# Performance work log

Measured on AMD Instinct MI355X. Metric: run time of the kernel, lower is better.

Reference implementation:

```python
"""Interleaved hybrid decoder trunk: DEPTH layers, layer i uses token mixer (i mod 2).
Mixer 0 is an xLSTM mLSTM matrix memory evaluated chunkwise. Mixer 1 is DeepSeek-V3 style
multi-head latent attention with QK-norm. Every layer is wrapped in a Conformer macaron pair
of half-step SwiGLU FFNs:
  x = x + 1/2 FFN1(RMSNorm(x)); x = x + Mixer(RMSNorm(x)); x = x + 1/2 FFN2(RMSNorm(x)).
Inputs : x (BATCH, SEQ, D_MODEL) float32, positions (BATCH, SEQ) int32, per-layer parameters
         stacked along a leading layer axis.
Output : (BATCH, SEQ, D_MODEL) residual stream after DEPTH layers.
"""
import jax, jax.numpy as jnp
from jax import lax

D_MODEL = 2048
BATCH = 1
SEQ = 16384
DEPTH = 2

N_MIXERS = 2
N_MLSTM_LAYERS = (DEPTH + 1) // 2
N_MLA_LAYERS = DEPTH // 2
D_FF = 5632
RMS_EPS = 1e-6

MLSTM_HEADS = 4
MLSTM_DQK = D_MODEL // (2 * MLSTM_HEADS)
MLSTM_DV = D_MODEL // MLSTM_HEADS
MLSTM_CHUNK = 64
MLSTM_SPLITS = [MLSTM_HEADS * MLSTM_DQK,
                2 * MLSTM_HEADS * MLSTM_DQK,
                2 * MLSTM_HEADS * MLSTM_DQK + MLSTM_HEADS * MLSTM_DV,
                2 * MLSTM_HEADS * MLSTM_DQK + 2 * MLSTM_HEADS * MLSTM_DV,
                2 * MLSTM_HEADS * MLSTM_DQK + 2 * MLSTM_HEADS * MLSTM_DV + MLSTM_HEADS]
MLSTM_IN = MLSTM_SPLITS[-1] + MLSTM_HEADS

MLA_HEADS = 16
MLA_Q_RANK = 512
MLA_KV_RANK = 512
MLA_NOPE = 128
MLA_ROPE = 64
MLA_V = 128
MLA_QK = MLA_NOPE + MLA_ROPE
MLA_IN = MLA_Q_RANK + MLA_KV_RANK + MLA_ROPE
ROPE_THETA = 10000.0
Q_BLOCK = 128


def rms_norm(x, g):
    xf = x.astype(jnp.float32)
    y = xf * lax.rsqrt(jnp.mean(xf * xf, axis=-1, keepdims=True) + RMS_EPS)
    return (y * g.astype(jnp.float32)).astype(x.dtype)


def swiglu_ffn(x, w_gate_up, w_down):
    gate, up = jnp.split(x @ w_gate_up, 2, axis=-1)
    return (jax.nn.silu(gate) * up) @ w_down


def mlstm_mixer(x, w_in, gate_bias, head_norm, w_out):
    '''Chunkwise-parallel stabilised mLSTM. x: (B, S, D) -> (B, S, D).'''
    B, S, _ = x.shape
    H, dqk, dv, L = MLSTM_HEADS, MLSTM_DQK, MLSTM_DV, MLSTM_CHUNK
    nc = S // L
    f32 = jnp.float32
    q, k, v, o, ig, fg = jnp.split(x @ w_in, MLSTM_SPLITS, axis=-1)

    def to_chunks(t, d):
        return t.reshape(B, nc, L, H, d).transpose(1, 0, 3, 2, 4).astype(f32)

    def gate_chunks(t):
        return t.astype(f32).reshape(B, nc, L, H).transpose(1, 0, 3, 2)

    qc = to_chunks(q, dqk) * (dqk ** -0.5)
    kc = to_chunks(k, dqk)
    vc = to_chunks(v, dv)
    igc = gate_chunks(ig + gate_bias[0])
    lfc = jax.nn.log_sigmoid(gate_chunks(fg + gate_bias[1]))
    causal = jnp.tril(jnp.ones((L, L), dtype=bool))

    def step(carry, inp):
        C, n, m = carry
        qb, kb, vb, ib, lfb = inp
        b = jnp.cumsum(lfb, axis=-1)
        dmat = jnp.where(causal, b[..., :, None] - b[..., None, :] + ib[..., None, :], -jnp.inf)
        inter = b + m[..., None]
        m_t = jnp.maximum(inter, jnp.max(dmat, axis=-1))
        w = jnp.einsum('bhtd,bhsd->bhts', qb, kb) * jnp.exp(dmat - m_t[..., None])
        a = jnp.exp(inter - m_t)
        num = a[..., None] * jnp.einsum('bhtd,bhvd->bhtv', qb, C) + jnp.einsum('bhts,bhsv->bhtv', w, vb)
        den = a * jnp.einsum('bhtd,bhd->bht', qb, n) + jnp.sum(w, axis=-1)
        h = num / jnp.maximum(jnp.abs(den), jnp.exp(-m_t))[..., None]
        b_last = b[..., -1]
        g = b_last[..., None] - b + ib
        m_new = jnp.maximum(b_last + m, jnp.max(g, axis=-1))
        decay = jnp.exp(b_last + m - m_new)
        wk = jnp.exp(g - m_new[..., None])
        C = decay[..., None, None] * C + jnp.einsum('bhs,bhsv,bhsd->bhvd', wk, vb, kb)
        n = decay[..., None] * n + jnp.einsum('bhs,bhsd->bhd', wk, kb)
        return (C, n, m_new), h

    init = (jnp.zeros((B, H, dv, dqk), f32), jnp.zeros((B, H, dqk), f32), jnp.zeros((B, H), f32))
    _, hc = lax.scan(step, init, (qc, kc, vc, igc, lfc))
    h = hc.transpose(1, 0, 3, 2, 4).reshape(B, S, H, dv)
    h = rms_norm(h, head_norm.reshape(H, dv)).reshape(B, S, H * dv).astype(x.dtype)
    return (jax.nn.sigmoid(o) * h) @ w_out


def apply_rope(t, cos, sin):
    t1, t2 = jnp.split(t.astype(jnp.float32), 2, axis=-1)
    return jnp.concatenate([t1 * cos - t2 * sin, t2 * cos + t1 * sin], axis=-1).astype(t.dtype)


def mla_mixer(x, positions, w_in, q_norm, kv_norm, w_uq, w_ukv, qk_norm, w_out):
    '''Multi-head latent attention, causal, with QK-norm. x: (B, S, D) -> (B, S, D).'''
    B, S, _ = x.shape
    H = MLA_HEADS
    c_q, c_kv, k_rope = jnp.split(x @ w_in, [MLA_Q_RANK, MLA_Q_RANK + MLA_KV_RANK], axis=-1)
    q = (rms_norm(c_q, q_norm) @ w_uq).reshape(B, S, H, MLA_QK)
    kv = (rms_norm(c_kv, kv_norm) @ w_ukv).reshape(B, S, H, MLA_NOPE + MLA_V)
    q_nope, q_rope = jnp.split(q, [MLA_NOPE], axis=-1)
    k_nope, v = jnp.split(kv, [MLA_NOPE], axis=-1)
    q_nope = rms_norm(q_nope, qk_norm[0, :MLA_NOPE])
    q_rope = rms_norm(q_rope, qk_norm[0, MLA_NOPE:])
    k_nope = rms_norm(k_nope, qk_norm[1, :MLA_NOPE])
    k_rope = rms_norm(k_rope, qk_norm[1, MLA_NOPE:])
    freqs = ROPE_THETA ** (-jnp.arange(0, MLA_ROPE, 2, dtype=jnp.float32) / MLA_ROPE)
    ang = positions.astype(jnp.float32)[..., None] * freqs
    cos, sin = jnp.cos(ang), jnp.sin(ang)
    q_rope = apply_rope(q_rope, cos[:, :, None, :], sin[:, :, None, :])
    k_rope = apply_rope(k_rope, cos, sin)
    scale = MLA_QK ** -0.5
    nb = S // Q_BLOCK
    qn_blocks = (q_nope * scale).reshape(B, nb, Q_BLOCK, H, MLA_NOPE).transpose(1, 0, 2, 3, 4)
    qr_blocks = (q_rope * scale).reshape(B, nb, Q_BLOCK, H, MLA_ROPE).transpose(1, 0, 2, 3, 4)
    key_pos = jnp.arange(S)

    def attend(args):
        qn, qr, start = args
        s = (jnp.einsum('bqhd,bkhd->bhqk', qn, k_nope)
             + jnp.einsum('bqhr,bkr->bhqk', qr, k_rope)).astype(jnp.float32)
        qpos = start + jnp.arange(Q_BLOCK)
        s = jnp.where(key_pos[None, :] <= qpos[:, None], s, -jnp.inf)
        p = jax.nn.softmax(s, axis=-1).astype(v.dtype)
        return jnp.einsum('bhqk,bkhd->bqhd', p, v)

    o = lax.map(attend, (qn_blocks, qr_blocks, jnp.arange(nb) * Q_BLOCK))
    o = o.transpose(1, 0, 2, 3, 4).reshape(B, S, H * MLA_V)
    return o @ w_out


def setup_inputs(seed: int = 0) -> dict:
    key = jax.random.key(seed)
    ks = jax.random.split(key, 24)
    f32 = jnp.float32

    def w(k, shape, fan_in):
        return jax.random.normal(k, shape, f32) * (fan_in ** -0.5)

    def gain(k, shape):
        return 1.0 + 0.02 * jax.random.normal(k, shape, f32)

    NM, NA = N_MLSTM_LAYERS, N_MLA_LAYERS
    gate_bias = jnp.stack([0.1 * jax.random.normal(ks[12], (NM, MLSTM_HEADS), f32),
                           3.0 + 0.5 * jax.random.normal(ks[13], (NM, MLSTM_HEADS), f32)], axis=1)
    return {
        'x': jax.random.normal(ks[0], (BATCH, SEQ, D_MODEL), f32),
        'positions': jnp.broadcast_to(jnp.arange(SEQ, dtype=jnp.int32), (BATCH, SEQ)),
        'ffn1_norm': gain(ks[1], (DEPTH, D_MODEL)),
        'ffn1_w_gate_up': w(ks[2], (DEPTH, D_MODEL, 2 * D_FF), D_MODEL),
        'ffn1_w_down': w(ks[3], (DEPTH, D_FF, D_MODEL), D_FF),
        'mix_norm': gain(ks[4], (DEPTH, D_MODEL)),
        'ffn2_norm': gain(ks[5], (DEPTH, D_MODEL)),
        'ffn2_w_gate_up': w(ks[6], (DEPTH, D_MODEL, 2 * D_FF), D_MODEL),
        'ffn2_w_down': w(ks[7], (DEPTH, D_FF, D_MODEL), D_FF),
        'mlstm_w_in': w(ks[8], (NM, D_MODEL, MLSTM_IN), D_MODEL),
        'mlstm_gate_bias': gate_bias,
        'mlstm_head_norm': gain(ks[9], (NM, MLSTM_HEADS * MLSTM_DV)),
        'mlstm_w_out': w(ks[10], (NM, MLSTM_HEADS * MLSTM_DV, D_MODEL), MLSTM_HEADS * MLSTM_DV),
        'mla_w_in': w(ks[14], (NA, D_MODEL, MLA_IN), D_MODEL),
        'mla_q_norm': gain(ks[15], (NA, MLA_Q_RANK)),
        'mla_kv_norm': gain(ks[16], (NA, MLA_KV_RANK)),
        'mla_w_uq': w(ks[17], (NA, MLA_Q_RANK, MLA_HEADS * MLA_QK), MLA_Q_RANK),
        'mla_w_ukv': w(ks[18], (NA, MLA_KV_RANK, MLA_HEADS * (MLA_NOPE + MLA_V)), MLA_KV_RANK),
        'mla_qk_norm': gain(ks[19], (NA, 2, MLA_QK)),
        'mla_w_out': w(ks[20], (NA, MLA_HEADS * MLA_V, D_MODEL), MLA_HEADS * MLA_V),
    }


def reference(x, positions, ffn1_norm, ffn1_w_gate_up, ffn1_w_down, mix_norm,
              ffn2_norm, ffn2_w_gate_up, ffn2_w_down,
              mlstm_w_in, mlstm_gate_bias, mlstm_head_norm, mlstm_w_out,
              mla_w_in, mla_q_norm, mla_kv_norm, mla_w_uq, mla_w_ukv, mla_qk_norm, mla_w_out):
    for i in range(DEPTH):
        x = x + 0.5 * swiglu_ffn(rms_norm(x, ffn1_norm[i]), ffn1_w_gate_up[i], ffn1_w_down[i])
        h = rms_norm(x, mix_norm[i])
        j = i // N_MIXERS
        if i % N_MIXERS == 0:
            y = mlstm_mixer(h, mlstm_w_in[j], mlstm_gate_bias[j], mlstm_head_norm[j], mlstm_w_out[j])
        else:
            y = mla_mixer(h, positions, mla_w_in[j], mla_q_norm[j], mla_kv_norm[j],
                          mla_w_uq[j], mla_w_ukv[j], mla_qk_norm[j], mla_w_out[j])
        x = x + y
        x = x + 0.5 * swiglu_ffn(rms_norm(x, ffn2_norm[i]), ffn2_w_gate_up[i], ffn2_w_down[i])
    return x
```

## Files before the change

kernel.hip:

```cpp
#include <hip/hip_runtime.h>
#include <hip/hip_cooperative_groups.h>
#include <cstdio>
#include <cstdint>
namespace cg = cooperative_groups;

#define LAS __attribute__((address_space(3)))
typedef unsigned short bf16_t;
typedef short bf16x8 __attribute__((ext_vector_type(8)));
typedef short s16x4 __attribute__((ext_vector_type(4)));
typedef float f32x4 __attribute__((ext_vector_type(4)));
typedef float f32x16 __attribute__((ext_vector_type(16)));
typedef unsigned u32x4 __attribute__((ext_vector_type(4)));
typedef unsigned u32x2 __attribute__((ext_vector_type(2)));

constexpr int M = 16384, D = 2048, FF = 5632;
constexpr float EPS = 1e-6f;
constexpr int NWAVES = 8;
constexpr int LDS_BYTES = 147456;
#ifndef REP_ATT
#define REP_ATT 1
#endif
#define REP_MLSTM 1
#define REP_CONV 1
#define REP_GU 1
// ... 362 lines not shown

__device__ __forceinline__ void mlstm_stage_b(bf16_t* DC, float* DN, const float* SC, float* MS, int bid, int nblk, int tid) {
    for (int e4 = bid * 512 + tid; e4 < 131072; e4 += nblk * 512) {
        const int h = __builtin_amdgcn_readfirstlane(e4 >> 15);
        const bool do_n = (e4 & 32767) < 256, do_m = (e4 & 32767) == 0;
        u32x2* p = (u32x2*)DC + e4;
        float* np = DN + (size_t)h * 256 + (e4 & 255);
        float s0 = 0.f, s1 = 0.f, s2 = 0.f, s3 = 0.f, sn = 0.f, m = 0.f;
        u32x2 xa[16]; float na[16];
#pragma unroll
        for (int i = 0; i < 16; ++i) { xa[i] = p[(size_t)i * 131072]; na[i] = do_n ? np[(size_t)i * 1024] : 0.f; }
        for (int c = 0; c < 256; c += 16) {
            u32x2 xb[16]; float nb[16];
            const int cn = (c + 16 < 256) ? c + 16 : c;
#pragma unroll
            for (int i = 0; i < 16; ++i) { xb[i] = p[(size_t)(cn + i) * 131072]; nb[i] = do_n ? np[(size_t)(cn + i) * 1024] : 0.f; }
#pragma unroll
            for (int i = 0; i < 16; ++i) {
                const float blast = SC[((c + i) * 4 + h) * 2], mloc = SC[((c + i) * 4 + h) * 2 + 1];
                const float mn = fmaxf(blast + m, mloc), al = __expf(blast + m - mn), be = __expf(mloc - mn);
                u32x2 w; w.x = pk2(s0, s1); w.y = pk2(s2, s3);
                p[(size_t)(c + i) * 131072] = w;
                if (do_n) np[(size_t)(c + i) * 1024] = sn;
                if (do_m) MS[(c + i) * 4 + h] = m;
                s0 = al * s0 + be * bflo(xa[i].x); s1 = al * s1 + be * bfhi(xa[i].x); s2 = al * s2 + be * bflo(xa[i].y); s3 = al * s3 + be * bfhi(xa[i].y);
                sn = al * sn + be * na[i]; m = mn;
            }
#pragma unroll
            for (int i = 0; i < 16; ++i) { xa[i] = xb[i]; na[i] = nb[i]; }
        }
    }
}

__device__ __forceinline__ void mlstm_stage_c(LAS unsigned char* lds, const bf16_t* QKO, const bf16_t* KVT, const float* G, const float* gbias, const bf16_t* DC, const float* DN,
                                              const float* MS, const float* hnorm, bf16_t* HG, int bid, int nblk, int tid) {
    asm volatile("" : "+v"(tid));
    const int lane = tid & 63, wave = __builtin_amdgcn_readfirstlane(tid >> 6), r32 = lane & 31, hi = lane >> 5;
    LAS float* sB = (LAS float*)lds; LAS float* sI = sB + 64; LAS float* sMt = sB + 128; LAS float* sA = sB + 192; LAS float* sDinv = sB + 256;
    LAS float* sQn = sB + 320;
    LAS float* sSsq = sB + 832;
    LAS unsigned char* sW = lds + 5376;
    for (int u = bid; u < 1024; u += nblk) {
        const int c = u >> 2, h = u & 3, t0 = c * 64;
        if (wave == 0) {
            const float ig = G[(size_t)(t0 + lane) * 8 + h] + gbias[h];
            const float lf = log_sigmoid(G[(size_t)(t0 + lane) * 8 + 4 + h] + gbias[4 + h]);
            const float b = scan_add(lf, lane);
            const float mc = MS[c * 4 + h];
            const float pm = scan_max(ig - b, lane);
            const float mt = b + fmaxf(mc, pm);
            sB[lane] = b; sI[lane] = ig; sMt[lane] = mt; sA[lane] = expf(b + mc - mt);
        }
        { const int t = tid & 63, part = tid >> 6;
          const bf16_t* qp = QKO + (size_t)(t0 + t) * 4096 + h * 256 + part * 32; const float* np = DN + (size_t)(c * 4 + h) * 256 + part * 32;
          float s = 0.f;
#pragma unroll
          for (int j = 0; j < 4; ++j) { const u32x4 qv = *(const u32x4*)(qp + j * 8); const f32x4 n0 = *(const f32x4*)(np + j * 8), n1 = *(const f32x4*)(np + j * 8 + 4);
              s += bflo(qv.x) * n0.x + bfhi(qv.x) * n0.y + bflo(qv.y) * n0.z + bfhi(qv.y) * n0.w + bflo(qv.z) * n1.x + bfhi(qv.z) * n1.y + bflo(qv.w) * n1.z + bfhi(qv.w) * n1.w; }
          sQn[part * 64 + t] = s; }
        __syncthreads();
        if (wave < 4) {
            const int sb = wave >> 1, tb = wave & 1;
            f32x16 acc = f32x16{};
            const bf16_t* kp = QKO + (size_t)(t0 + sb * 32 + r32) * 4096 + 1024 + h * 256 + hi * 8;
            const bf16_t* qp = QKO + (size_t)(t0 + tb * 32 + r32) * 4096 + h * 256 + hi * 8;
#pragma unroll
            for (int ks = 0; ks < 16; ++ks) acc = __builtin_amdgcn_mfma_f32_32x32x16_bf16(*(const bf16x8*)(kp + ks * 16), *(const bf16x8*)(qp + ks * 16), acc, 0, 0, 0);
            const int t = tb * 32 + r32; const float bt = sB[t], mt = sMt[t];
#pragma unroll
            for (int gq = 0; gq < 4; ++gq) { const int s0 = sb * 32 + 8 * gq + 4 * hi; float wv[4];
#pragma unroll
                for (int e = 0; e < 4; ++e) { const int s = s0 + e; wv[e] = (s <= t) ? acc[4 * gq + e] * expf(bt - sB[s] + sI[s] - mt) : 0.f; }
                u32x2 w; w.x = pk2(wv[0], wv[1]); w.y = pk2(wv[2], wv[3]);
                *(LAS u32x2*)(sW + t * 144 + s0 * 2) = w; }
        }
        __syncthreads();
        if (wave == 0) { const int t = lane; float rs = 0.f;
#pragma unroll
            for (int j = 0; j < 8; ++j) { const u32x4 w = *(const LAS u32x4*)(sW + t * 144 + j * 16);
                rs += (bflo(w.x) + bfhi(w.x)) + (bflo(w.y) + bfhi(w.y)) + (bflo(w.z) + bfhi(w.z)) + (bflo(w.w) + bfhi(w.w)); }
            float qn = 0.f;
#pragma unroll
            for (int p = 0; p < 8; ++p) qn += sQn[p * 64 + t];
            const float den = sA[t] * qn + rs;
            sDinv[t] = 1.0f / fmaxf(fabsf(den), expf(-sMt[t])); }
        f32x16 acc[2][2];
#pragma unroll
        for (int a = 0; a < 2; ++a) { acc[a][0] = f32x16{}; acc[a][1] = f32x16{}; }
        { const bf16_t* q0p = QKO + (size_t)(t0 + r32) * 4096 + h * 256 + hi * 8; const bf16_t* q1p = q0p + (size_t)32 * 4096;
          const bf16_t* s0p = DC + ((size_t)((c * 4 + h) * 512 + wave * 64 + r32)) * 256 + hi * 8; const bf16_t* s1p = s0p + 32 * 256;
#pragma unroll
          for (int ks = 0; ks < 16; ++ks) { const bf16x8 b0 = *(const bf16x8*)(q0p + ks * 16), b1 = *(const bf16x8*)(q1p + ks * 16);
              const bf16x8 a0 = *(const bf16x8*)(s0p + ks * 16), a1 = *(const bf16x8*)(s1p + ks * 16);
              acc[0][0] = __builtin_amdgcn_mfma_f32_32x32x16_bf16(a0, b0, acc[0][0], 0, 0, 0); acc[0][1] = __builtin_amdgcn_mfma_f32_32x32x16_bf16(a0, b1, acc[0][1], 0, 0, 0);
              acc[1][0] = __builtin_amdgcn_mfma_f32_32x32x16_bf16(a1, b0, acc[1][0], 0, 0, 0); acc[1][1] = __builtin_amdgcn_mfma_f32_32x32x16_bf16(a1, b1, acc[1][1], 0, 0, 0); } }
        { const float a0 = sA[r32], a1 = sA[32 + r32];
#pragma unroll
          for (int vb = 0; vb < 2; ++vb) { acc[vb][0] *= a0; acc[vb][1] *= a1; } }
        { const bf16_t* v0p = KVT + (size_t)(h * 512 + wave * 64 + r32) * M + t0 + hi * 8; const bf16_t* v1p = v0p + (size_t)32 * M;
#pragma unroll
          for (int ks = 0; ks < 4; ++ks) { const bf16x8 b0 = *(const LAS bf16x8*)(sW + r32 * 144 + ks * 32 + hi * 16), b1 = *(const LAS bf16x8*)(sW + (32 + r32) * 144 + ks * 32 + hi * 16);
              const bf16x8 a0 = *(const bf16x8*)(v0p + ks * 16), a1 = *(const bf16x8*)(v1p + ks * 16);
              acc[0][0] = __builtin_amdgcn_mfma_f32_32x32x16_bf16(a0, b0, acc[0][0], 0, 0, 0); acc[0][1] = __builtin_amdgcn_mfma_f32_32x32x16_bf16(a0, b1, acc[0][1], 0, 0, 0);
              acc[1][0] = __builtin_amdgcn_mfma_f32_32x32x16_bf16(a1, b0, acc[1][0], 0, 0, 0); acc[1][1] = __builtin_amdgcn_mfma_f32_32x32x16_bf16(a1, b1, acc[1][1], 0, 0, 0); } }
        __syncthreads();
#pragma unroll
        for (int tb = 0; tb < 2; ++tb) { const float dinv = sDinv[tb * 32 + r32]; float ss = 0.f;
#pragma unroll
            for (int vb = 0; vb < 2; ++vb) { acc[vb][tb] *= dinv;
#pragma unroll
                for (int r = 0; r < 16; ++r) ss += acc[vb][tb][r] * acc[vb][tb][r]; }
            ss += __shfl_xor(ss, 32);
            if (hi == 0) sSsq[wave * 64 + tb * 32 + r32] = ss; }
        __syncthreads();
#pragma unroll
        for (int tb = 0; tb < 2; ++tb) { const int t = tb * 32 + r32; float tot = 0.f;
#pragma unroll
            for (int w = 0; w < 8; ++w) tot += sSsq[w * 64 + t];
            const float rstd = 1.0f / sqrtf(tot * (1.0f / 512.0f) + EPS);
#pragma unroll
            for (int vb = 0; vb < 2; ++vb)
#pragma unroll
                for (int gq = 0; gq < 4; ++gq) { const int v0 = wave * 64 + vb * 32 + 8 * gq + 4 * hi;
                    const u32x2 ow = *(const u32x2*)(QKO + (size_t)(t0 + t) * 4096 + 2048 + h * 512 + v0);
                    const f32x4 gn = *(const f32x4*)(hnorm + h * 512 + v0);
                    const float o0 = acc[vb][tb][4 * gq] * rstd * gn.x * sigmoidf_(bflo(ow.x)), o1 = acc[vb][tb][4 * gq + 1] * rstd * gn.y * sigmoidf_(bfhi(ow.x));
                    const float o2 = acc[vb][tb][4 * gq + 2] * rstd * gn.z * sigmoidf_(bflo(ow.y)), o3 = acc[vb][tb][4 * gq + 3] * rstd * gn.w * sigmoidf_(bfhi(ow.y));
                    u32x2 w; w.x = pk2(o0, o1); w.y = pk2(o2, o3);
                    *(u32x2*)(HG + (size_t)(t0 + t) * 2048 + h * 512 + v0) = w; } }
        __syncthreads();
    }
}

__device__ __forceinline__ void mla_latent_norm(const float* C, const float* qn, const float* kvn, bf16_t* CQN, bf16_t* CKVN, float* KR) {
    const int tid = opaque_tid(), lane = tid & 63, gw = blockIdx.x * NWAVES + __builtin_amdgcn_readfirstlane(tid >> 6), ngw = gridDim.x * NWAVES;
    for (int m = gw; m < M; m += ngw) {
        KR[(size_t)m * 64 + lane] = C[(size_t)m * 1280 + 1024 + lane];
        const float* cr = C + (size_t)m * 1280 + 4 * lane;
        f32x4 a[2], b[2]; float sa = 0.f, sb = 0.f;
#pragma unroll
        for (int j = 0; j < 2; ++j) { a[j] = *(const f32x4*)(cr + 256 * j); b[j] = *(const f32x4*)(cr + 512 + 256 * j);
            sa += (a[j].x * a[j].x + a[j].y * a[j].y) + (a[j].z * a[j].z + a[j].w * a[j].w); sb += (b[j].x * b[j].x + b[j].y * b[j].y) + (b[j].z * b[j].z + b[j].w * b[j].w); }
        const float ra = 1.0f / sqrtf(wave_sum(sa) * (1.0f / 512.0f) + EPS), rb = 1.0f / sqrtf(wave_sum(sb) * (1.0f / 512.0f) + EPS);
#pragma unroll
        for (int j = 0; j < 2; ++j) { const f32x4 ga = *(const f32x4*)(qn + 4 * lane + 256 * j), gb = *(const f32x4*)(kvn + 4 * lane + 256 * j);
            u32x2 w; w.x = pk2(a[j].x * ra * ga.x, a[j].y * ra * ga.y); w.y = pk2(a[j].z * ra * ga.z, a[j].w * ra * ga.w);
            *(u32x2*)(CQN + (size_t)m * 512 + 4 * lane + 256 * j) = w;
            w.x = pk2(b[j].x * rb * gb.x, b[j].y * rb * gb.y); w.y = pk2(b[j].z * rb * gb.z, b[j].w * rb * gb.w);
            *(u32x2*)(CKVN + (size_t)m * 512 + 4 * lane + 256 * j) = w; }
    }
}
__device__ __forceinline__ void mla_qk_norm_rope(bf16_t* Q, const bf16_t* KVRAW, const float* KR, const int* pos, const float* qkn, bf16_t* KF, LAS unsigned char* lds) {
    const int tid = opaque_tid(), lane = tid & 63, wave = __builtin_amdgcn_readfirstlane(tid >> 6), gw = blockIdx.x * NWAVES + wave, ngw = gridDim.x * NWAVES;
    LAS unsigned short* skr = (LAS unsigned short*)(lds + wave * 512);
    LAS float* scs = (LAS float*)(lds + wave * 512 + 128);
    const float QS = 0.07216878364870322f * 1.4426950408889634f;
    const int i32 = lane & 31;
    const double freq = exp2(-(double)i32 * (13.287712379549449 / 32.0));
    const float gkr = qkn[192 + 128 + lane];
    const int kh = lane >> 2, kp = lane & 3;
    f32x4 gk[8], gq[8], gra[2], grb[2];
#pragma unroll
    for (int e = 0; e < 8; ++e) { gk[e] = *(const f32x4*)(qkn + 192 + kp * 32 + e * 4); gq[e] = *(const f32x4*)(qkn + kp * 32 + e * 4); }
#pragma unroll
    for (int e = 0; e < 2; ++e) { gra[e] = *(const f32x4*)(qkn + 128 + kp * 8 + e * 4); grb[e] = *(const f32x4*)(qkn + 160 + kp * 8 + e * 4); }
    for (int m = gw; m < M; m += ngw) {
        const double ang = (double)pos[m] * freq;
        const double red = ang - 6.283185307179586476925 * rint(ang * 0.15915494309189533577);
        const float sn = sinf((float)red), cs = cosf((float)red);
        scs[lane] = (lane < 32) ? cs : sn;
        { const float x = KR[(size_t)m * 64 + lane]; const float r = 1.0f / sqrtf(wave_sum(x * x) * (1.0f / 64.0f) + EPS);
          const float xn = x * r * gkr; const float pr = __shfl_xor(xn, 32);
          const float kr = (lane < 32) ? (xn * cs - pr * sn) : (xn * cs + pr * sn);
          skr[lane] = (unsigned short)f2bf(kr); }
        { const bf16_t* kp_ = KVRAW + (size_t)m * 4096 + kh * 256 + kp * 32; bf16_t* kf_ = KF + (size_t)m * 3072 + kh * 192;
          u32x4 w[4]; float ss = 0.f;
#pragma unroll
          for (int e = 0; e < 4; ++e) { w[e] = *(const u32x4*)(kp_ + e * 8);
              ss += (bflo(w[e].x) * bflo(w[e].x) + bfhi(w[e].x) * bfhi(w[e].x)) + (bflo(w[e].y) * bflo(w[e].y) + bfhi(w[e].y) * bfhi(w[e].y))
                  + (bflo(w[e].z) * bflo(w[e].z) + bfhi(w[e].z) * bfhi(w[e].z)) + (bflo(w[e].w) * bflo(w[e].w) + bfhi(w[e].w) * bfhi(w[e].w)); }
          ss += __shfl_xor(ss, 1); ss += __shfl_xor(ss, 2);
          const float r3 = 1.0f / sqrtf(ss * (1.0f / 128.0f) + EPS);
#pragma unroll
          for (int e = 0; e < 4; ++e) { const f32x4 g0 = gk[2 * e], g1 = gk[2 * e + 1]; u32x4 o;
              o.x = pk2(bflo(w[e].x) * r3 * g0.x, bfhi(w[e].x) * r3 * g0.y); o.y = pk2(bflo(w[e].y) * r3 * g0.z, bfhi(w[e].y) * r3 * g0.w);
              o.z = pk2(bflo(w[e].z) * r3 * g1.x, bfhi(w[e].z) * r3 * g1.y); o.w = pk2(bflo(w[e].w) * r3 * g1.z, bfhi(w[e].w) * r3 * g1.w);
              *(u32x4*)(kf_ + kp * 32 + e * 8) = o; }
          asm volatile("s_waitcnt lgkmcnt(0)" ::: "memory");
          const u32x4 k0 = *(const LAS u32x4*)(skr + kp * 16), k1 = *(const LAS u32x4*)(skr + kp * 16 + 8);
          *(u32x4*)(kf_ + 128 + kp * 16) = k0; *(u32x4*)(kf_ + 128 + kp * 16 + 8) = k1; }
        { bf16_t* qp_ = Q + (size_t)m * 3072 + kh * 192;
          u32x4 w[4]; float s1 = 0.f;
#pragma unroll
          for (int e = 0; e < 4; ++e) { w[e] = *(const u32x4*)(qp_ + kp * 32 + e * 8);
              s1 += (bflo(w[e].x) * bflo(w[e].x) + bfhi(w[e].x) * bfhi(w[e].x)) + (bflo(w[e].y) * bflo(w[e].y) + bfhi(w[e].y) * bfhi(w[e].y))
                  + (bflo(w[e].z) * bflo(w[e].z) + bfhi(w[e].z) * bfhi(w[e].z)) + (bflo(w[e].w) * bflo(w[e].w) + bfhi(w[e].w) * bfhi(w[e].w)); }
          const u32x4 ra = *(const u32x4*)(qp_ + 128 + kp * 8), rb = *(const u32x4*)(qp_ + 160 + kp * 8);
          const float xa[8] = {bflo(ra.x), bfhi(ra.x), bflo(ra.y), bfhi(ra.y), bflo(ra.z), bfhi(ra.z), bflo(ra.w), bfhi(ra.w)};
          const float xb[8] = {bflo(rb.x), bfhi(rb.x), bflo(rb.y), bfhi(rb.y), bflo(rb.z), bfhi(rb.z), bflo(rb.w), bfhi(rb.w)};
          float s2 = 0.f;
#pragma unroll
          for (int e = 0; e < 8; ++e) s2 += xa[e] * xa[e] + xb[e] * xb[e];
          s1 += __shfl_xor(s1, 1); s1 += __shfl_xor(s1, 2); s2 += __shfl_xor(s2, 1); s2 += __shfl_xor(s2, 2);
          const float r1 = QS / sqrtf(s1 * (1.0f / 128.0f) + EPS), r2 = QS / sqrtf(s2 * (1.0f / 64.0f) + EPS);
#pragma unroll
          for (int e = 0; e < 4; ++e) { const f32x4 g0 = gq[2 * e], g1 = gq[2 * e + 1]; u32x4 o;
              o.x = pk2(bflo(w[e].x) * r1 * g0.x, bfhi(w[e].x) * r1 * g0.y); o.y = pk2(bflo(w[e].y) * r1 * g0.z, bfhi(w[e].y) * r1 * g0.w);
              o.z = pk2(bflo(w[e].z) * r1 * g1.x, bfhi(w[e].z) * r1 * g1.y); o.w = pk2(bflo(w[e].w) * r1 * g1.z, bfhi(w[e].w) * r1 * g1.w);
              *(u32x4*)(qp_ + kp * 32 + e * 8) = o; }
          const f32x4 c0 = *(const LAS f32x4*)(scs + kp * 8), c1 = *(const LAS f32x4*)(scs + kp * 8 + 4), n0 = *(const LAS f32x4*)(scs + 32 + kp * 8), n1 = *(const LAS f32x4*)(scs + 32 + kp * 8 + 4);
          const float cc[8] = {c0.x, c0.y, c0.z, c0.w, c1.x, c1.y, c1.z, c1.w}, nn[8] = {n0.x, n0.y, n0.z, n0.w, n1.x, n1.y, n1.z, n1.w};
          const float ga[8] = {gra[0].x, gra[0].y, gra[0].z, gra[0].w, gra[1].x, gra[1].y, gra[1].z, gra[1].w}, gb[8] = {grb[0].x, grb[0].y, grb[0].z, grb[0].w, grb[1].x, grb[1].y, grb[1].z, grb[1].w};
          float oa[8], ob[8];
#pragma unroll
          for (int e = 0; e < 8; ++e) { const float x1 = xa[e] * r2 * ga[e], x2 = xb[e] * r2 * gb[e]; oa[e] = x1 * cc[e] - x2 * nn[e]; ob[e] = x2 * cc[e] + x1 * nn[e]; }
          u32x4 o1, o2;
          o1.x = pk2(oa[0], oa[1]); o1.y = pk2(oa[2], oa[3]); o1.z = pk2(oa[4], oa[5]); o1.w = pk2(oa[6], oa[7]);
          o2.x = pk2(ob[0], ob[1]); o2.y = pk2(ob[2], ob[3]); o2.z = pk2(ob[4], ob[5]); o2.w = pk2(ob[6], ob[7]);
          *(u32x4*)(qp_ + 128 + kp * 8) = o1; *(u32x4*)(qp_ + 160 + kp * 8) = o2; }
    }
}

namespace att {
constexpr int SHM_V = 16384, SHM_K = 24576, OFF_V = 0, OFF_K = 3 * SHM_V, OFF_WS = OFF_K + 3 * SHM_K;
#define SBAR() __builtin_amdgcn_sched_barrier(0)
__device__ __forceinline__ int v_st(int k, int c) { const int kk = (k & ~0xC) | ((k & 4) << 1) | ((k & 8) >> 1); return ((kk >> 3) * 4 + (c >> 5)) * 512 + ((kk & 7) * 32 + (c & 31)) * 2; }
__device__ __forceinline__ int v_rd_base(int lane) { return ((lane & 3) << 3) | (((lane >> 2) & 3) << 6) | (((lane >> 4) & 1) << 5) | (((lane >> 5) & 1) << 8); }
constexpr int v_rd_off(int d0, int ks, int half) { return d0 * 512 + ks * 4096 + half * 2048; }
__device__ __forceinline__ int crow(int r, int hi) { return (r & 3) + 8 * (r >> 2) + 4 * hi; }
__device__ __forceinline__ unsigned cvtpk(float lo, float hi) { unsigned r; asm volatile("v_cvt_pk_bf16_f32 %0, %1, %2" : "=v"(r) : "v"(lo), "v"(hi)); return r; }
__device__ __forceinline__ void mask_tile(f32x16& p0, f32x16& p1, int dq) {
    const float NEG = -__builtin_inff();
#pragma unroll
    for (int r = 0; r < 16; ++r) { const int c = (r & 3) + 8 * (r >> 2);
        if (dq - c < 0) p0[r] = NEG;
        if (dq - c - 32 < 0) p1[r] = NEG; }
}
__device__ __forceinline__ void partialSM(f32x16& p0, f32x16& p1, float& m_reg, float& alpha) {
    float pmax = p0[0];
#pragma unroll
    for (int r = 1; r < 16; ++r) pmax = fmaxf(pmax, p0[r]);
#pragma unroll
    for (int r = 0; r < 16; ++r) pmax = fmaxf(pmax, p1[r]);
    { auto rr = __builtin_amdgcn_permlane32_swap(__float_as_uint(pmax), __float_as_uint(pmax), false, false);
      pmax = fmaxf(__uint_as_float(rr[0]), __uint_as_float(rr[1])); }
    float mn;
    if (__builtin_expect(__all(pmax - m_reg <= 8.0f), 1)) { mn = m_reg; alpha = 1.f; }
    else { mn = fmaxf(m_reg, pmax); alpha = __builtin_amdgcn_exp2f(m_reg - mn); m_reg = mn; }
#pragma unroll
    for (int r = 0; r < 16; ++r) p0[r] = __builtin_amdgcn_exp2f(p0[r] - mn);
#pragma unroll
    for (int r = 0; r < 16; ++r) p1[r] = __builtin_amdgcn_exp2f(p1[r] - mn);
}
__device__ __forceinline__ void finishSM(f32x16& p0, f32x16& p1, float alpha, float& l_reg, bf16x8& pa0, bf16x8& pa1, bf16x8& pa2, bf16x8& pa3) {
    float ps = 0;
#pragma unroll
    for (int r = 0; r < 16; ++r) ps += p0[r];
#pragma unroll
    for (int r = 0; r < 16; ++r) ps += p1[r];
    { auto rr = __builtin_amdgcn_permlane32_swap(__float_as_uint(ps), __float_as_uint(ps), false, false);
      ps = __uint_as_float(rr[0]) + __uint_as_float(rr[1]); }
    l_reg = l_reg * alpha + ps;
#define PK4(P, B_, OUT) do { unsigned a0 = cvtpk(P[B_+0], P[B_+1]), a1 = cvtpk(P[B_+2], P[B_+3]);                          \
        unsigned b0 = cvtpk(P[B_+4], P[B_+5]), b1 = cvtpk(P[B_+6], P[B_+7]);                                             \
        auto r0 = __builtin_amdgcn_permlane32_swap(a0, b0, false, false); auto r1 = __builtin_amdgcn_permlane32_swap(a1, b1, false, false); \
        u32x4 w = {r0[0], r1[0], r0[1], r1[1]}; OUT = *reinterpret_cast<bf16x8*>(&w); } while (0)
    PK4(p0, 0, pa0); PK4(p0, 8, pa1); PK4(p1, 0, pa2); PK4(p1, 8, pa3);
#undef PK4
}
__device__ __forceinline__ int kswz(int row, int colB) { return row * 384 + (colB ^ (((row >> 1) & 7) << 4)); }
__device__ __forceinline__ void qkt(f32x16& p0, f32x16& p1, const LAS unsigned char* Kb, int r32, int hi, const bf16x8* qr) {
    p0 = f32x16{}; p1 = f32x16{};
    const LAS unsigned char* kb[4];
#pragma unroll
    for (int dd = 0; dd < 4; ++dd) kb[dd] = Kb + kswz(r32, dd * 32 + hi * 16);
#pragma unroll
    for (int d0 = 0; d0 < 12; ++d0) { const LAS unsigned char* a = kb[d0 & 3] + (d0 >> 2) * 128;
        const bf16x8 b0 = *(const LAS bf16x8*)a;
        const bf16x8 b1 = *(const LAS bf16x8*)(a + 32 * 384);
        p0 = __builtin_amdgcn_mfma_f32_32x32x16_bf16(b0, qr[d0], p0, 0, 0, 0);
        p1 = __builtin_amdgcn_mfma_f32_32x32x16_bf16(b1, qr[d0], p1, 0, 0, 0); }
}
__device__ __forceinline__ void pv_tile(f32x16* o, int vb0, bf16x8 pa0, bf16x8 pa1, bf16x8 pa2, bf16x8 pa3) {
#define TRRD(dst, off) asm volatile("ds_read_b64_tr_b16 %0, %1 offset:%2" : "=&v"(dst) : "v"(vb0), "i"(off) : "memory")
#define RD8(S, d0) do { constexpr int b_ = v_rd_off(d0, 0, 0); TRRD(S##l0, b_); TRRD(S##h0, b_ + 2048); TRRD(S##l1, b_ + 4096); TRRD(S##h1, b_ + 6144); \
        TRRD(S##l2, b_ + 8192); TRRD(S##h2, b_ + 10240); TRRD(S##l3, b_ + 12288); TRRD(S##h3, b_ + 14336); } while (0)
#define MM4(S, d0) do { \
        o[d0] = __builtin_amdgcn_mfma_f32_32x32x16_bf16(pa0, (bf16x8){S##l0[0], S##l0[1], S##l0[2], S##l0[3], S##h0[0], S##h0[1], S##h0[2], S##h0[3]}, o[d0], 0, 0, 0); \
        o[d0] = __builtin_amdgcn_mfma_f32_32x32x16_bf16(pa1, (bf16x8){S##l1[0], S##l1[1], S##l1[2], S##l1[3], S##h1[0], S##h1[1], S##h1[2], S##h1[3]}, o[d0], 0, 0, 0); \
        o[d0] = __builtin_amdgcn_mfma_f32_32x32x16_bf16(pa2, (bf16x8){S##l2[0], S##l2[1], S##l2[2], S##l2[3], S##h2[0], S##h2[1], S##h2[2], S##h2[3]}, o[d0], 0, 0, 0); \
        o[d0] = __builtin_amdgcn_mfma_f32_32x32x16_bf16(pa3, (bf16x8){S##l3[0], S##l3[1], S##l3[2], S##l3[3], S##h3[0], S##h3[1], S##h3[2], S##h3[3]}, o[d0], 0, 0, 0); } while (0)
#define WAITL(n) do { asm volatile("s_waitcnt lgkmcnt(" #n ")" ::: "memory"); SBAR(); } while (0)
    s16x4 Al0, Al1, Al2, Al3, Ah0, Ah1, Ah2, Ah3, Bl0, Bl1, Bl2, Bl3, Bh0, Bh1, Bh2, Bh3;
    RD8(A, 0); RD8(B, 1); SBAR();
    WAITL(8); MM4(A, 0); SBAR();
    RD8(A, 2); SBAR();
    WAITL(8); MM4(B, 1); SBAR();
    RD8(B, 3); SBAR();
    WAITL(8); MM4(A, 2); SBAR();
    WAITL(0); MM4(B, 3);
#undef WAITL
#undef MM4
#undef RD8
#undef TRRD
}
__device__ __forceinline__ void attn_unit(unsigned char* ldsg, const bf16_t* QF, const bf16_t* KF, const bf16_t* KVRAW, bf16_t* O, int h, int qb, int tid) {
    asm volatile("" : "+v"(tid));
    LAS unsigned char* lds = (LAS unsigned char*)ldsg;
    const int wid = __builtin_amdgcn_readfirstlane(tid >> 6), lane = tid & 63, r32 = lane & 31, hi = lane >> 5;
    const int q0 = qb * 256, NT = 4 * (qb + 1);
    const int qlo = q0 + wid * 32, qm = qlo + r32 - 4 * hi;
    LAS float* ws = (LAS float*)(lds + OFF_WS) + wid * 64; LAS float* li_l = ws; LAS float* al_l = ws + 32;
    const int sr = tid >> 4, sc = (tid & 15) * 8, vst0 = v_st(sr, sc), vst1 = v_st(32 + sr, sc);
    int kkey[3], kch[3], kls[3];
#pragma unroll
    for (int i = 0; i < 3; ++i) { const int cid = tid + 512 * i; kkey[i] = cid / 24; kch[i] = cid - kkey[i] * 24; kls[i] = kswz(kkey[i], kch[i] * 16); }
    const bf16_t* Kh = KF + h * 192; const bf16_t* Vh = KVRAW + h * 256 + 128;
    const int vb_base = (int)(unsigned)(uintptr_t)(ldsg + OFF_V) + v_rd_base(lane);
    bf16x8 qr[12];
#pragma unroll
    for (int d0 = 0; d0 < 12; ++d0) qr[d0] = *(const bf16x8*)(QF + (size_t)(qlo + r32) * 3072 + h * 192 + d0 * 16 + hi * 8);
    bf16x8 stK[3], stV[2];
#define ALOAD(kb_) do { _Pragma("unroll") for (int i = 0; i < 3; ++i) stK[i] = *(const bf16x8*)(Kh + (size_t)((kb_) + kkey[i]) * 3072 + kch[i] * 8); \
        stV[0] = *(const bf16x8*)(Vh + (size_t)((kb_) + sr) * 4096 + sc); stV[1] = *(const bf16x8*)(Vh + (size_t)((kb_) + 32 + sr) * 4096 + sc); } while (0)
#define AWRITE(bf) do { _Pragma("unroll") for (int i = 0; i < 3; ++i) *(LAS bf16x8*)(lds + OFF_K + (bf) * SHM_K + kls[i]) = stK[i]; \
        *(LAS bf16x8*)(lds + OFF_V + (bf) * SHM_V + vst0) = stV[0]; *(LAS bf16x8*)(lds + OFF_V + (bf) * SHM_V + vst1) = stV[1]; } while (0)
    ALOAD(0); AWRITE(0);
    ALOAD(64);
    __syncthreads();
    float m_reg = -1e30f, l_reg = 0.f; f32x16 o[4];
#pragma unroll
    for (int d = 0; d < 4; ++d) o[d] = f32x16{};
    int sj = 0, sn = 1;
    for (int j = 0; j < NT; ++j) {
        const int kb = j * 64;
        if (j + 1 < NT) { AWRITE(sn); if (j + 2 < NT) ALOAD(kb + 128); }
        if (kb <= qlo + 31) {
            f32x16 p0, p1; float alpha; bf16x8 pa0, pa1, pa2, pa3;
            qkt(p0, p1, lds + OFF_K + sj * SHM_K, r32, hi, qr);
            if (kb + 63 > qlo) mask_tile(p0, p1, qm - kb);
            partialSM(p0, p1, m_reg, alpha);
            finishSM(p0, p1, alpha, l_reg, pa0, pa1, pa2, pa3);
            if (__any(alpha < 1.f)) { if (hi == 0) al_l[r32] = alpha; asm volatile("s_waitcnt lgkmcnt(0)" ::: "memory");
#pragma unroll
                for (int d_ = 0; d_ < 4; ++d_)
#pragma unroll
                    for (int r = 0; r < 16; ++r) o[d_][r] *= al_l[crow(r, hi)]; }
            SBAR();
            pv_tile(o, vb_base + sj * SHM_V, pa0, pa1, pa2, pa3);
        }
        sj = sn; sn = (sn == 2) ? 0 : sn + 1;
        __syncthreads();
    }
#undef ALOAD
#undef AWRITE
    if (hi == 0) li_l[r32] = l_reg; asm volatile("s_waitcnt lgkmcnt(0)" ::: "memory");
    float rli[16];
#pragma unroll
    for (int r = 0; r < 16; ++r) rli[r] = 1.0f / li_l[crow(r, hi)];
    bf16_t* Ow = O + (size_t)qlo * 2048 + h * 128;
#pragma unroll
    for (int r = 0; r < 16; ++r) { const int orow = crow(r, hi);
#pragma unroll
        for (int d0 = 0; d0 < 4; ++d0) { const float v = o[d0][r] * rli[r]; const float vn = __shfl_xor(v, 1);
            if ((r32 & 1) == 0) *(unsigned*)(Ow + (size_t)orow * 2048 + d0 * 32 + r32) = cvtpk(v, vn); } }
    __syncthreads();
}
#undef SBAR
}


#define XB_TMO      128
#define XB_XCNT(j)  (256  + 64 * (j))
#define XB_XSUB(j)  (1280 + 64 * (j))
#define XB_XGEN(j)  (2304 + 64 * (j))
#define XB_TOP      3328
#define XB_TOPGEN   3392
#define XCD_BAR_WORDS 3456
#define XB_SPIN_CAP (1u << 22)
__device__ __forceinline__ unsigned xb_ld(unsigned* p)              { return __hip_atomic_load(p, __ATOMIC_RELAXED, __HIP_MEMORY_SCOPE_AGENT); }
__device__ __forceinline__ unsigned xb_add(unsigned* p, unsigned v) { return __hip_atomic_fetch_add(p, v, __ATOMIC_RELAXED, __HIP_MEMORY_SCOPE_AGENT); }
__device__ __forceinline__ unsigned xb_xcc_id() { return (unsigned)__builtin_amdgcn_s_getreg((3 << 11) | 20) & 0xFu; }
#define XB_SPIN(cond, bar) do { unsigned _sp = 0; while (cond) { __builtin_amdgcn_s_sleep(1); \
    if ((++_sp & 255u) == 0u) { if (xb_ld(&(bar)[XB_TMO])) break; if (_sp > XB_SPIN_CAP) { atomicAdd(&(bar)[XB_TMO], 1u); break; } } } } while (0)
struct XcdBarrier { unsigned* bar; unsigned x; volatile LAS unsigned* st; };
__device__ __forceinline__ XcdBarrier xcd_barrier_post(unsigned* bar, volatile LAS unsigned* st) {
    XcdBarrier b; b.bar = bar; b.x = xb_xcc_id(); b.st = st;
    if (threadIdx.x == 0) (void)xb_add(&bar[XB_XCNT(b.x)], 1u);
    return b;
}
__device__ __forceinline__ void xcd_barrier_complete(unsigned* bar, unsigned x, unsigned& nloc, unsigned& nx) {
    const unsigned G = gridDim.x * gridDim.y * gridDim.z;
    unsigned sum, cnt, mine, sp = 0u;
    for (;;) {
        sum = 0u; cnt = 0u; mine = 0u;
#pragma unroll
        for (unsigned j = 0; j < 16; ++j) { const unsigned c = xb_ld(&bar[XB_XCNT(j)]); sum += c; cnt += (c > 0u) ? 1u : 0u; mine = (j == x) ? c : mine; }
        if (sum == G) break;
        __builtin_amdgcn_s_sleep(1);
        if ((++sp & 255u) == 0u) { if (xb_ld(&bar[XB_TMO])) break; if (sp > XB_SPIN_CAP) { atomicAdd(&bar[XB_TMO], 1u); break; } }
    }
    nloc = mine > 0u ? mine : 1u; nx = cnt > 0u ? cnt : 1u;
}
__device__ __forceinline__ void xcd_barrier(const XcdBarrier& b) {
    asm volatile("s_waitcnt vmcnt(0)" ::: "memory");
    __syncthreads();
    if (threadIdx.x == 0) {
        unsigned* bar = b.bar;
        __builtin_amdgcn_s_waitcnt(0);
        unsigned nloc = b.st[0], nx = b.st[1];
        if (nloc == 0u) { xcd_barrier_complete(bar, b.x, nloc, nx); b.st[0] = nloc; b.st[1] = nx; }
        const unsigned old = xb_add(&bar[XB_XSUB(b.x)], 1u);
        const unsigned gen = old / nloc;
        if (old + 1u == (gen + 1u) * nloc) {
            __builtin_amdgcn_fence(__ATOMIC_RELEASE, "agent");
            asm volatile("s_waitcnt vmcnt(0)" ::: "memory");
            const unsigned og = xb_add(&bar[XB_TOP], 1u);
            const unsigned tg = og / nx;
            if (og + 1u == (tg + 1u) * nx) xb_add(&bar[XB_TOPGEN], 1u);
            else XB_SPIN(xb_ld(&bar[XB_TOPGEN]) == tg, bar);
            __builtin_amdgcn_fence(__ATOMIC_ACQUIRE, "agent");
            xb_add(&bar[XB_XGEN(b.x)], 1u);
            asm volatile("s_waitcnt vmcnt(0)" ::: "memory");
        } else {
            XB_SPIN(xb_ld(&bar[XB_XGEN(b.x)]) == gen, bar);
            __builtin_amdgcn_fence(__ATOMIC_ACQUIRE, "agent");
            asm volatile("s_waitcnt vmcnt(0)" ::: "memory");
        }
    }
    __syncthreads();
}

constexpr size_t MiB = (size_t)1 << 20;
constexpr size_t OFF_XN = 1 * MiB;
constexpr size_t OFF_XB = OFF_XN + 64 * MiB;
constexpr size_t OFF_WGU = OFF_XB + 64 * MiB;
constexpr size_t OFF_WD = OFF_WGU + 44 * MiB;
constexpr size_t OFF_WMIA = OFF_WD + 22 * MiB;
constexpr size_t OFF_WMIB = OFF_WMIA + 17 * MiB;
constexpr size_t OFF_WMO = OFF_WMIB + 12 * MiB;
constexpr size_t OFF_WAI = OFF_WMO + 8 * MiB;
constexpr size_t OFF_WUQ = OFF_WAI + 5 * MiB;
constexpr size_t OFF_WUKV = OFF_WUQ + 3 * MiB;
constexpr size_t OFF_WAO = OFF_WUKV + 4 * MiB;
constexpr size_t OFF_BIG = OFF_WAO + 8 * MiB;
constexpr size_t OFF_H = OFF_BIG;
constexpr size_t OFF_WGU2 = OFF_BIG + 180 * MiB;
constexpr size_t OFF_WD2 = OFF_WGU2 + 44 * MiB;
constexpr size_t OFF_SSQ = 131072;
constexpr size_t OFF_QKO = OFF_BIG;
constexpr size_t OFF_KVT = OFF_QKO + 128 * MiB;
constexpr size_t OFF_DC = OFF_KVT + 96 * MiB;
constexpr size_t OFF_DN = OFF_DC + 256 * MiB;
constexpr size_t OFF_G = OFF_DN + 1 * MiB;
constexpr size_t OFF_SC = OFF_G + 1 * MiB;
constexpr size_t OFF_MS = OFF_SC + 65536;
constexpr size_t END_MLSTM = OFF_MS + 65536;
constexpr size_t OFF_C = OFF_BIG;
constexpr size_t OFF_KF = OFF_C;
constexpr size_t OFF_CQN = OFF_KF + 96 * MiB;
constexpr size_t OFF_CKVN = OFF_CQN + 16 * MiB;
constexpr size_t OFF_Q = OFF_CKVN + 16 * MiB;
constexpr size_t OFF_KVRAW = OFF_Q + 96 * MiB;
constexpr size_t OFF_KR = OFF_KVRAW + 128 * MiB;
constexpr size_t END_MLA = OFF_KR + 4 * MiB;
constexpr size_t WS_NEED = END_MLA > END_MLSTM ? END_MLA : END_MLSTM;

struct Args {
    const float* x; const int* pos;
    const float* ffn1_norm; const float* ffn1_wgu; const float* ffn1_wd; const float* mix_norm; const float* ffn2_norm; const float* ffn2_wgu; const float* ffn2_wd;
    const float* ml_win; const float* ml_gb; const float* ml_hn; const float* ml_wout;
    const float* mla_win; const float* mla_qn; const float* mla_kvn; const float* mla_wuq; const float* mla_wukv; const float* mla_qkn; const float* mla_wout;
    float* out; unsigned char* ws;
};

__global__ void __launch_bounds__(NWAVES * 64, 2) mega_fwd(Args a) {
    extern __shared__ __attribute__((aligned(16))) unsigned char lds_g[];
    cg::grid_group grid = cg::this_grid();
    LAS unsigned char* lds = (LAS unsigned char*)lds_g;
    const int tid = threadIdx.x;
    const int G = gridDim.x, bid = blockIdx.x;
    const int vcu = (G % 8 == 0) ? (bid % 8) * (G / 8) + bid / 8 : bid;
    volatile LAS unsigned* bst = (volatile LAS unsigned*)(lds + LDS_BYTES - 64);
    if (tid < 16) bst[tid] = 0u;
    __syncthreads();
    XcdBarrier xbar = xcd_barrier_post((unsigned*)a.ws + 4096, bst);
#define GSYNC() xcd_barrier(xbar)
    unsigned char* ws = a.ws;
    bf16_t* XN = (bf16_t*)(ws + OFF_XN);
    bf16_t* WGU = (bf16_t*)(ws + OFF_WGU); bf16_t* WD = (bf16_t*)(ws + OFF_WD);
    bf16_t* WMIA = (bf16_t*)(ws + OFF_WMIA); bf16_t* WMIB = (bf16_t*)(ws + OFF_WMIB); bf16_t* WMO = (bf16_t*)(ws + OFF_WMO);
    bf16_t* WAI = (bf16_t*)(ws + OFF_WAI); bf16_t* WUQ = (bf16_t*)(ws + OFF_WUQ); bf16_t* WUKV = (bf16_t*)(ws + OFF_WUKV); bf16_t* WAO = (bf16_t*)(ws + OFF_WAO);
    bf16_t* Hb = (bf16_t*)(ws + OFF_H);
    bf16_t* QKO = (bf16_t*)(ws + OFF_QKO); bf16_t* KVT = (bf16_t*)(ws + OFF_KVT); bf16_t* DC = (bf16_t*)(ws + OFF_DC);
// ... 107 lines not shown
```

Before: 7.057 ms.

## Fold running max into QK^T MFMA accumulator and restructure Q norm-rope per head

After: 6.983 ms. About the same (-1.0%).

```diff
diff --git a/kernel.hip b/kernel.hip
--- a/kernel.hip
+++ b/kernel.hip
@@ -538,23 +538,19 @@
 }
 __device__ __forceinline__ void mla_qk_norm_rope(bf16_t* Q, const bf16_t* KVRAW, const float* KR, const int* pos, const float* qkn, bf16_t* KF, LAS unsigned char* lds) {
     const int tid = opaque_tid(), lane = tid & 63, wave = __builtin_amdgcn_readfirstlane(tid >> 6), gw = blockIdx.x * NWAVES + wave, ngw = gridDim.x * NWAVES;
-    LAS unsigned short* skr = (LAS unsigned short*)(lds + wave * 512);
-    LAS float* scs = (LAS float*)(lds + wave * 512 + 128);
+    LAS unsigned short* skr = (LAS unsigned short*)(lds + wave * 256);
     const float QS = 0.07216878364870322f * 1.4426950408889634f;
     const int i32 = lane & 31;
     const double freq = exp2(-(double)i32 * (13.287712379549449 / 32.0));
-    const float gkr = qkn[192 + 128 + lane];
+    const float gqn0 = qkn[2 * lane], gqn1 = qkn[2 * lane + 1], gqr = qkn[128 + lane], gkr = qkn[192 + 128 + lane];
     const int kh = lane >> 2, kp = lane & 3;
-    f32x4 gk[8], gq[8], gra[2], grb[2];
-#pragma unroll
-    for (int e = 0; e < 8; ++e) { gk[e] = *(const f32x4*)(qkn + 192 + kp * 32 + e * 4); gq[e] = *(const f32x4*)(qkn + kp * 32 + e * 4); }
-#pragma unroll
-    for (int e = 0; e < 2; ++e) { gra[e] = *(const f32x4*)(qkn + 128 + kp * 8 + e * 4); grb[e] = *(const f32x4*)(qkn + 160 + kp * 8 + e * 4); }
+    f32x4 gk[8];
+#pragma unroll
+    for (int e = 0; e < 8; ++e) gk[e] = *(const f32x4*)(qkn + 192 + kp * 32 + e * 4);
     for (int m = gw; m < M; m += ngw) {
         const double ang = (double)pos[m] * freq;
         const double red = ang - 6.283185307179586476925 * rint(ang * 0.15915494309189533577);
         const float sn = sinf((float)red), cs = cosf((float)red);
-        scs[lane] = (lane < 32) ? cs : sn;
         { const float x = KR[(size_t)m * 64 + lane]; const float r = 1.0f / sqrtf(wave_sum(x * x) * (1.0f / 64.0f) + EPS);
           const float xn = x * r * gkr; const float pr = __shfl_xor(xn, 32);
           const float kr = (lane < 32) ? (xn * cs - pr * sn) : (xn * cs + pr * sn);
@@ -575,35 +571,21 @@
           asm volatile("s_waitcnt lgkmcnt(0)" ::: "memory");
           const u32x4 k0 = *(const LAS u32x4*)(skr + kp * 16), k1 = *(const LAS u32x4*)(skr + kp * 16 + 8);
           *(u32x4*)(kf_ + 128 + kp * 16) = k0; *(u32x4*)(kf_ + 128 + kp * 16 + 8) = k1; }
-        { bf16_t* qp_ = Q + (size_t)m * 3072 + kh * 192;
-          u32x4 w[4]; float s1 = 0.f;
-#pragma unroll
-          for (int e = 0; e < 4; ++e) { w[e] = *(const u32x4*)(qp_ + kp * 32 + e * 8);
-              s1 += (bflo(w[e].x) * bflo(w[e].x) + bfhi(w[e].x) * bfhi(w[e].x)) + (bflo(w[e].y) * bflo(w[e].y) + bfhi(w[e].y) * bfhi(w[e].y))
-                  + (bflo(w[e].z) * bflo(w[e].z) + bfhi(w[e].z) * bfhi(w[e].z)) + (bflo(w[e].w) * bflo(w[e].w) + bfhi(w[e].w) * bfhi(w[e].w)); }
-          const u32x4 ra = *(const u32x4*)(qp_ + 128 + kp * 8), rb = *(const u32x4*)(qp_ + 160 + kp * 8);
-          const float xa[8] = {bflo(ra.x), bfhi(ra.x), bflo(ra.y), bfhi(ra.y), bflo(ra.z), bfhi(ra.z), bflo(ra.w), bfhi(ra.w)};
-          const float xb[8] = {bflo(rb.x), bfhi(rb.x), bflo(rb.y), bfhi(rb.y), bflo(rb.z), bfhi(rb.z), bflo(rb.w), bfhi(rb.w)};
-          float s2 = 0.f;
-#pragma unroll
-          for (int e = 0; e < 8; ++e) s2 += xa[e] * xa[e] + xb[e] * xb[e];
-          s1 += __shfl_xor(s1, 1); s1 += __shfl_xor(s1, 2); s2 += __shfl_xor(s2, 1); s2 += __shfl_xor(s2, 2);
-          const float r1 = QS / sqrtf(s1 * (1.0f / 128.0f) + EPS), r2 = QS / sqrtf(s2 * (1.0f / 64.0f) + EPS);
-#pragma unroll
-          for (int e = 0; e < 4; ++e) { const f32x4 g0 = gq[2 * e], g1 = gq[2 * e + 1]; u32x4 o;
-              o.x = pk2(bflo(w[e].x) * r1 * g0.x, bfhi(w[e].x) * r1 * g0.y); o.y = pk2(bflo(w[e].y) * r1 * g0.z, bfhi(w[e].y) * r1 * g0.w);
-              o.z = pk2(bflo(w[e].z) * r1 * g1.x, bfhi(w[e].z) * r1 * g1.y); o.w = pk2(bflo(w[e].w) * r1 * g1.z, bfhi(w[e].w) * r1 * g1.w);
-              *(u32x4*)(qp_ + kp * 32 + e * 8) = o; }
-          const f32x4 c0 = *(const LAS f32x4*)(scs + kp * 8), c1 = *(const LAS f32x4*)(scs + kp * 8 + 4), n0 = *(const LAS f32x4*)(scs + 32 + kp * 8), n1 = *(const LAS f32x4*)(scs + 32 + kp * 8 + 4);
-          const float cc[8] = {c0.x, c0.y, c0.z, c0.w, c1.x, c1.y, c1.z, c1.w}, nn[8] = {n0.x, n0.y, n0.z, n0.w, n1.x, n1.y, n1.z, n1.w};
-          const float ga[8] = {gra[0].x, gra[0].y, gra[0].z, gra[0].w, gra[1].x, gra[1].y, gra[1].z, gra[1].w}, gb[8] = {grb[0].x, grb[0].y, grb[0].z, grb[0].w, grb[1].x, grb[1].y, grb[1].z, grb[1].w};
-          float oa[8], ob[8];
-#pragma unroll
-          for (int e = 0; e < 8; ++e) { const float x1 = xa[e] * r2 * ga[e], x2 = xb[e] * r2 * gb[e]; oa[e] = x1 * cc[e] - x2 * nn[e]; ob[e] = x2 * cc[e] + x1 * nn[e]; }
-          u32x4 o1, o2;
-          o1.x = pk2(oa[0], oa[1]); o1.y = pk2(oa[2], oa[3]); o1.z = pk2(oa[4], oa[5]); o1.w = pk2(oa[6], oa[7]);
-          o2.x = pk2(ob[0], ob[1]); o2.y = pk2(ob[2], ob[3]); o2.z = pk2(ob[4], ob[5]); o2.w = pk2(ob[6], ob[7]);
-          *(u32x4*)(qp_ + 128 + kp * 8) = o1; *(u32x4*)(qp_ + 160 + kp * 8) = o2; }
+        bf16_t* qrow = Q + (size_t)m * 3072;
+#pragma unroll 4
+        for (int hh = 0; hh < 16; ++hh) {
+            const unsigned qw = *(const unsigned*)(qrow + hh * 192 + 2 * lane);
+            const float qr_ = bf2f(qrow[hh * 192 + 128 + lane]);
+            const float q0 = bflo(qw), q1 = bfhi(qw);
+            float s1 = q0 * q0 + q1 * q1, s2 = qr_ * qr_;
+#pragma unroll
+            for (int o = 1; o < 64; o <<= 1) { s1 += __shfl_xor(s1, o); s2 += __shfl_xor(s2, o); }
+            const float r1 = QS / sqrtf(s1 * (1.0f / 128.0f) + EPS), r2 = 1.0f / sqrtf(s2 * (1.0f / 64.0f) + EPS);
+            *(unsigned*)(qrow + hh * 192 + 2 * lane) = pk2(q0 * r1 * gqn0, q1 * r1 * gqn1);
+            const float xn = qr_ * r2 * gqr; const float pr = __shfl_xor(xn, 32);
+            const float qo = ((lane < 32) ? (xn * cs - pr * sn) : (xn * cs + pr * sn)) * QS;
+            qrow[hh * 192 + 128 + lane] = (unsigned short)f2bf(qo);
+        }
     }
 }
 
@@ -622,7 +604,7 @@
         if (dq - c < 0) p0[r] = NEG;
         if (dq - c - 32 < 0) p1[r] = NEG; }
 }
-__device__ __forceinline__ void partialSM(f32x16& p0, f32x16& p1, float& m_reg, float& alpha) {
+__device__ __forceinline__ void partialSM(f32x16& p0, f32x16& p1, float& m_reg, float& alpha, f32x16& negm) {
     float pmax = p0[0];
 #pragma unroll
     for (int r = 1; r < 16; ++r) pmax = fmaxf(pmax, p0[r]);
@@ -630,13 +612,16 @@
     for (int r = 0; r < 16; ++r) pmax = fmaxf(pmax, p1[r]);
     { auto rr = __builtin_amdgcn_permlane32_swap(__float_as_uint(pmax), __float_as_uint(pmax), false, false);
       pmax = fmaxf(__uint_as_float(rr[0]), __uint_as_float(rr[1])); }
-    float mn;
-    if (__builtin_expect(__all(pmax - m_reg <= 8.0f), 1)) { mn = m_reg; alpha = 1.f; }
-    else { mn = fmaxf(m_reg, pmax); alpha = __builtin_amdgcn_exp2f(m_reg - mn); m_reg = mn; }
-#pragma unroll
-    for (int r = 0; r < 16; ++r) p0[r] = __builtin_amdgcn_exp2f(p0[r] - mn);
-#pragma unroll
-    for (int r = 0; r < 16; ++r) p1[r] = __builtin_amdgcn_exp2f(p1[r] - mn);
+    if (__builtin_expect(__all(pmax <= 8.0f), 1)) { alpha = 1.f; }
+    else { const float dl = fmaxf(pmax, 0.f); m_reg += dl; alpha = __builtin_amdgcn_exp2f(-dl);
+#pragma unroll
+        for (int r = 0; r < 16; ++r) { p0[r] -= dl; p1[r] -= dl; }
+#pragma unroll
+        for (int r = 0; r < 16; ++r) negm[r] = -m_reg; }
+#pragma unroll
+    for (int r = 0; r < 16; ++r) p0[r] = __builtin_amdgcn_exp2f(p0[r]);
+#pragma unroll
+    for (int r = 0; r < 16; ++r) p1[r] = __builtin_amdgcn_exp2f(p1[r]);
 }
 __device__ __forceinline__ void finishSM(f32x16& p0, f32x16& p1, float alpha, float& l_reg, bf16x8& pa0, bf16x8& pa1, bf16x8& pa2, bf16x8& pa3) {
     float ps = 0;
@@ -655,8 +640,7 @@
 #undef PK4
 }
 __device__ __forceinline__ int kswz(int row, int colB) { return row * 384 + (colB ^ (((row >> 1) & 7) << 4)); }
-__device__ __forceinline__ void qkt(f32x16& p0, f32x16& p1, const LAS unsigned char* Kb, int r32, int hi, const bf16x8* qr) {
-    p0 = f32x16{}; p1 = f32x16{};
+__device__ __forceinline__ void qkt(f32x16& p0, f32x16& p1, const LAS unsigned char* Kb, int r32, int hi, const bf16x8* qr, const f32x16& negm) {
     const LAS unsigned char* kb[4];
 #pragma unroll
     for (int dd = 0; dd < 4; ++dd) kb[dd] = Kb + kswz(r32, dd * 32 + hi * 16);
@@ -664,8 +648,8 @@
     for (int d0 = 0; d0 < 12; ++d0) { const LAS unsigned char* a = kb[d0 & 3] + (d0 >> 2) * 128;
         const bf16x8 b0 = *(const LAS bf16x8*)a;
         const bf16x8 b1 = *(const LAS bf16x8*)(a + 32 * 384);
-        p0 = __builtin_amdgcn_mfma_f32_32x32x16_bf16(b0, qr[d0], p0, 0, 0, 0);
-        p1 = __builtin_amdgcn_mfma_f32_32x32x16_bf16(b1, qr[d0], p1, 0, 0, 0); }
+        p0 = __builtin_amdgcn_mfma_f32_32x32x16_bf16(b0, qr[d0], d0 == 0 ? negm : p0, 0, 0, 0);
+        p1 = __builtin_amdgcn_mfma_f32_32x32x16_bf16(b1, qr[d0], d0 == 0 ? negm : p1, 0, 0, 0); }
 }
 __device__ __forceinline__ void pv_tile(f32x16* o, int vb0, bf16x8 pa0, bf16x8 pa1, bf16x8 pa2, bf16x8 pa3) {
 #define TRRD(dst, off) asm volatile("ds_read_b64_tr_b16 %0, %1 offset:%2" : "=&v"(dst) : "v"(vb0), "i"(off) : "memory")
@@ -714,7 +698,8 @@
     ALOAD(0); AWRITE(0);
     ALOAD(64);
     __syncthreads();
-    float m_reg = -1e30f, l_reg = 0.f; f32x16 o[4];
+    float m_reg = 0.f, l_reg = 0.f; f32x16 o[4];
+    f32x16 negm = f32x16{}; asm volatile("" : "+v"(negm));
 #pragma unroll
     for (int d = 0; d < 4; ++d) o[d] = f32x16{};
     int sj = 0, sn = 1;
@@ -723,9 +708,9 @@
         if (j + 1 < NT) { AWRITE(sn); if (j + 2 < NT) ALOAD(kb + 128); }
         if (kb <= qlo + 31) {
             f32x16 p0, p1; float alpha; bf16x8 pa0, pa1, pa2, pa3;
-            qkt(p0, p1, lds + OFF_K + sj * SHM_K, r32, hi, qr);
+            qkt(p0, p1, lds + OFF_K + sj * SHM_K, r32, hi, qr, negm);
             if (kb + 63 > qlo) mask_tile(p0, p1, qm - kb);
-            partialSM(p0, p1, m_reg, alpha);
+            partialSM(p0, p1, m_reg, alpha, negm);
             finishSM(p0, p1, alpha, l_reg, pa0, pa1, pa2, pa3);
             if (__any(alpha < 1.f)) { if (hi == 0) al_l[r32] = alpha; asm volatile("s_waitcnt lgkmcnt(0)" ::: "memory");
 #pragma unroll
```
